# Performance work log

Hardware: AMD Instinct MI355X
Metric: run time of the kernel (lower is better)

## Reference

```python
"""Hybrid decoder trunk: 4 interleaved layers alternating two causal token mixers.

Layer i uses mixer (i mod 2): even layers = widened short gated convolution mixer (LFM2 style),
odd layers = widened dilated sliding-window attention (LongNet mixture of dilations) with QK-norm
and a T5 relative-position bias table shared by all attention layers. Each layer is a single
pre-RMSNorm residual sub-layer whose branch carries a Mamba-style SiLU gate path.

Inputs:  x (BATCH, SEQ, D_MODEL) float32 plus per-layer weights (see setup_inputs).
Output:  (BATCH, SEQ, D_MODEL) residual stream after DEPTH layers.
"""
import math
import jax, jax.numpy as jnp
from jax import lax

D_MODEL = 1024
BATCH = 4
SEQ = 4096
DEPTH = 4

N_MIXERS = 2
CONV_EXPAND = 2
CONV_WIDTH = D_MODEL * CONV_EXPAND
CONV_K = 3
HEAD_DIM = 64
HEADS_PER_GROUP = D_MODEL // HEAD_DIM
DILATED_GROUPS = ((128, 1), (512, 4), (2048, 16))
N_GROUPS = len(DILATED_GROUPS)
ATTN_WIDTH = HEADS_PER_GROUP * HEAD_DIM
QKV_COLS = N_GROUPS * 3 * ATTN_WIDTH
BLOCK = 128
N_BUCKETS = 32
MAX_DISTANCE = 2048
EPS = 1e-6
N_CONV_LAYERS = (DEPTH + 1) // 2
N_ATTN_LAYERS = DEPTH // 2


def rms_norm(x, g):
    xf = x.astype(jnp.float32)
    y = xf * lax.rsqrt(jnp.mean(xf * xf, axis=-1, keepdims=True) + EPS)
    return (y * g.astype(jnp.float32)).astype(x.dtype)


def t5_bucket(dist):
    """Causal T5 bucket of a non-negative token distance (int32)."""
    max_exact = N_BUCKETS // 2
    d = jnp.maximum(dist, 1).astype(jnp.float32)
    large = max_exact + (jnp.log(d / max_exact) / math.log(MAX_DISTANCE / max_exact)
                         * (N_BUCKETS - max_exact)).astype(jnp.int32)
    large = jnp.minimum(large, N_BUCKETS - 1)
    return jnp.where(dist < max_exact, dist, large)


def short_conv_mixer(h, w_in, w_conv, w_out):
    """y = W_out( silu(z) * B * conv3(C * u) ), causal depthwise width-3 conv.
    h: (B,S,D); w_in: (D, 4*E); w_conv: (K, E); w_out: (E, D)."""
    S = h.shape[1]
    proj = h @ w_in
    b_gate, c_gate, u, z = jnp.split(proj, 4, axis=-1)
    v = c_gate * u
    vp = jnp.pad(v, ((0, 0), (CONV_K - 1, 0), (0, 0)))
    conv = sum(w_conv[k] * vp[:, k:k + S] for k in range(CONV_K))
    y = b_gate * conv * jax.nn.silu(z)
    return y @ w_out


def dilated_group_attention(q, k, v, bias_tab, window, dilation):
    """Causal dilated sliding-window attention for one head group.
    Query t attends to keys t - dilation*j, j = 0..window/dilation, gathered by stride:
    the sequence is split into `dilation` residue classes, each a dense sub-sequence on which
    the pattern is a causal local window, evaluated with banded 128-query blocks.
    q,k,v: (B,S,H,Dh); bias_tab: (N_BUCKETS, H).
    Returns out (B,S,H,Dh) and log softmax denominator lse (B,S,H) in float32."""
    B, S, H, Dh = q.shape
    L = S // dilation
    nb = -(-L // BLOCK)
    Lp = nb * BLOCK
    span = window // dilation

    def to_sub(t):
        t = t.reshape(B, L, dilation, H, Dh).transpose(0, 2, 3, 1, 4)
        t = jnp.pad(t, ((0, 0), (0, 0), (0, 0), (0, Lp - L), (0, 0)))
        return t.reshape(B, dilation, H, nb, BLOCK, Dh)

    def band(t):
        prev = jnp.pad(t, ((0, 0), (0, 0), (0, 0), (1, 0), (0, 0), (0, 0)))[:, :, :, :-1]
        return jnp.concatenate([prev, t], axis=4)

    qs = to_sub(q)
    kb = band(to_sub(k))
    vb = band(to_sub(v))
    logits = jnp.einsum('brhnqd,brhnkd->brhnqk', qs, kb).astype(jnp.float32) * (HEAD_DIM ** -0.5)

    a = jnp.arange(BLOCK)[:, None]
    kk = jnp.arange(2 * BLOCK)[None, :]
    step = BLOCK + a - kk
    blk = jnp.arange(nb)[:, None, None]
    key_pos = (blk - 1) * BLOCK + kk[None]
    valid = (step >= 0) & (step <= span) & (key_pos >= 0)
    bucket = t5_bucket(jnp.clip(step, 0, span) * dilation)
    bias = bias_tab.astype(jnp.float32)[bucket].transpose(2, 0, 1)[:, None]

    logits = jnp.where(valid, logits + bias, -jnp.inf)
    lse = jax.nn.logsumexp(logits, axis=-1)
    probs = jnp.exp(logits - lse[..., None])
    out = jnp.einsum('brhnqk,brhnkd->brhnqd', probs.astype(v.dtype), vb)

    out = out.reshape(B, dilation, H, Lp, Dh)[:, :, :, :L]
    out = out.transpose(0, 3, 1, 2, 4).reshape(B, S, H, Dh)
    lse = lse.reshape(B, dilation, H, Lp)[:, :, :, :L]
    lse = lse.transpose(0, 3, 1, 2).reshape(B, S, H)
    return out, lse


def dilated_attention_mixer(h, w_in, q_gain, k_gain, w_out, rel_bias):
    """Single combined projection -> 3 dilation groups (q,k,v each) + SiLU gate path.
    Group outputs of the same head slot are merged weighted by their softmax denominators.
    h: (B,S,D); w_in: (D, QKV_COLS + ATTN_WIDTH); q_gain/k_gain: (G, Dh);
    w_out: (ATTN_WIDTH, D); rel_bias: (N_BUCKETS, G*H)."""
    B, S, _ = h.shape
    proj = h @ w_in
    qkv = proj[..., :QKV_COLS].reshape(B, S, N_GROUPS, 3, HEADS_PER_GROUP, HEAD_DIM)
    z = proj[..., QKV_COLS:]
    outs, lses = [], []
    for g, (window, dilation) in enumerate(DILATED_GROUPS):
        q = rms_norm(qkv[:, :, g, 0], q_gain[g])
        k = rms_norm(qkv[:, :, g, 1], k_gain[g])
        bias_g = rel_bias[:, g * HEADS_PER_GROUP:(g + 1) * HEADS_PER_GROUP]
        o, l = dilated_group_attention(q, k, qkv[:, :, g, 2], bias_g, window, dilation)
        outs.append(o)
        lses.append(l)
    alpha = jax.nn.softmax(jnp.stack(lses, axis=0), axis=0)
    o = jnp.sum(alpha[..., None] * jnp.stack(outs, axis=0).astype(jnp.float32), axis=0)
    y = o.reshape(B, S, ATTN_WIDTH).astype(h.dtype) * jax.nn.silu(z)
    return y @ w_out


def setup_inputs(seed: int = 0) -> dict:
    key = jax.random.key(seed)
    ks = jax.random.split(key, 12)
    f32 = jnp.float32
    nc, na = N_CONV_LAYERS, N_ATTN_LAYERS
    x = jax.random.normal(ks[0], (BATCH, SEQ, D_MODEL), f32)
    conv_norm = 1.0 + 0.1 * jax.random.normal(ks[1], (nc, D_MODEL), f32)
    conv_w_in = jax.random.normal(ks[2], (nc, D_MODEL, 4 * CONV_WIDTH), f32) * D_MODEL ** -0.5
    conv_w = jax.random.normal(ks[3], (nc, CONV_K, CONV_WIDTH), f32) * CONV_K ** -0.5
    conv_w_out = jax.random.normal(ks[4], (nc, CONV_WIDTH, D_MODEL), f32) * CONV_WIDTH ** -0.5
    attn_norm = 1.0 + 0.1 * jax.random.normal(ks[5], (na, D_MODEL), f32)
    attn_w_in = jax.random.normal(ks[6], (na, D_MODEL, QKV_COLS + ATTN_WIDTH), f32) * D_MODEL ** -0.5
    attn_q_gain = 1.0 + 0.1 * jax.random.normal(ks[7], (na, N_GROUPS, HEAD_DIM), f32)
    attn_k_gain = 1.0 + 0.1 * jax.random.normal(ks[8], (na, N_GROUPS, HEAD_DIM), f32)
    attn_w_out = jax.random.normal(ks[9], (na, ATTN_WIDTH, D_MODEL), f32) * ATTN_WIDTH ** -0.5
    rel_bias = 0.5 * jax.random.normal(ks[10], (N_BUCKETS, N_GROUPS * HEADS_PER_GROUP), f32)
    return {"x": x, "conv_norm": conv_norm, "conv_w_in": conv_w_in, "conv_w": conv_w,
            "conv_w_out": conv_w_out, "attn_norm": attn_norm, "attn_w_in": attn_w_in,
            "attn_q_gain": attn_q_gain, "attn_k_gain": attn_k_gain, "attn_w_out": attn_w_out,
            "rel_bias": rel_bias}


def reference(x, conv_norm, conv_w_in, conv_w, conv_w_out, attn_norm, attn_w_in,
              attn_q_gain, attn_k_gain, attn_w_out, rel_bias):
    for i in range(DEPTH):
        j = i // N_MIXERS
        if i % N_MIXERS == 0:
            h = rms_norm(x, conv_norm[j])
            x = x + short_conv_mixer(h, conv_w_in[j], conv_w[j], conv_w_out[j])
        else:
            h = rms_norm(x, attn_norm[j])
            x = x + dilated_attention_mixer(h, attn_w_in[j], attn_q_gain[j], attn_k_gain[j],
                                            attn_w_out[j], rel_bias)
    return x
```

## Files before the change

### kernel.hip

```cpp
#include <hip/hip_runtime.h>
#include <cstdio>
#include <cstdint>
#include <cmath>
#define MK_PER_PHASE 0
#define OPT_C1 1
#define OPT_RES 1
#define OPT_A1 1
#define OPT_A3 1
#define OPT_A2 1
#define FUSE_CONV 1
namespace pg8 {
#define PG8_LAS __attribute__((address_space(3)))
typedef unsigned short bf16_t;
typedef short bf16x8 __attribute__((ext_vector_type(8)));
typedef float f32x4 __attribute__((ext_vector_type(4)));
typedef unsigned u32x4 __attribute__((ext_vector_type(4)));
constexpr int BM = 256, BK = 64, HALF = 128, HTB = HALF * BK * 2  , STAGE_BYTES = 8 * HTB, NXCD = 8, WGM = 8;

__host__ __device__ __forceinline__ int lds_byte(int r, int c) { const int st = (r >> 4) * 2 + (c >> 5), rr = r & 15, cc = c & 31, ob = rr * 64 + cc * 2; return st * 1024 + (ob ^ (((ob >> 9) & 1) << 5)); }
__host__ __device__ __forceinline__ void stage_rc(int b, int& R, int& C) { const int st = b / 1024, sb = b % 1024, swz = sb ^ (((sb >> 9) & 1) << 5); R = (st >> 1) * 16 + swz / 64; C = (st & 1) * 32 + (swz % 64) / 2; }
__host__ __device__ __forceinline__ int perm32(int rho) { const int n = rho >> 4, i = rho & 15; return 8 * (i >> 2) + 4 * n + (i & 3); }

struct Unit { int pm, pn; };
struct Gemm { const bf16_t* A; const bf16_t* Bt; int M, N, K; };

struct StaticOrder {
    int nM, nN, nwg, G, c;
    __host__ __device__ void init(int M, int N, int G_, int c_) { nM = M / BM; nN = N / BM; nwg = nM * nN; G = G_; c = c_; }
    __host__ __device__ bool next(int i, Unit& u) const {
        const long L = (long)i * G + c; if (L >= nwg) return false;
        int wgid = (int)L; { const int q = nwg / NXCD, r = nwg % NXCD, xcd = wgid % NXCD, off = wgid / NXCD; wgid = (xcd < r ? xcd * (q + 1) : r * (q + 1) + (xcd - r) * q) + off; }
        const int nig = WGM * nN, gid = wgid / nig, fm = gid * WGM, gsz = (nM - fm) < WGM ? (nM - fm) : WGM;
        u.pm = fm + ((wgid % nig) % gsz); u.pn = (wgid % nig) / gsz; return true;
    }
    __device__ __forceinline__ void a_ready(const Unit&) const {}
    __device__ __forceinline__ void done(const Unit&) const {}
};

__device__ __forceinline__ unsigned cvt_pk_bf16(float lo, float hi) { unsigned r; asm volatile("v_cvt_pk_bf16_f32 %0, %1, %2" : "=v"(r) : "v"(lo), "v"(hi)); return r; }
typedef float f32x2 __attribute__((ext_vector_type(2)));

template <class Epi, class Sched, bool ALIGN_EPI = false, bool SP2 = false>
__device__ __forceinline__ void gemm_phase(PG8_LAS unsigned char* lds, const Gemm g, const Sched& S, const Epi& E) {
    const int tid = threadIdx.x, wid = __builtin_amdgcn_readfirstlane(tid >> 6), lane = tid & 63, wr = wid >> 2, wc = wid & 3, fr = lane & 15, fq = lane >> 4;
    const int K = g.K, nt = K / BK;
    unsigned voffA[2], voffB[2];
#pragma unroll
    for (int i = 0; i < 2; ++i) { int R, C; stage_rc(tid * 16 + i * 8192, R, C); const int Rb = Epi::PERM ? ((R & ~31) + perm32(R & 31)) : R;
        voffA[i] = (unsigned)(R * K + C) * 2u; voffB[i] = (unsigned)(Rb * K + C) * 2u; }
    const size_t kstep = (size_t)(BK * 2);
    const size_t hstep = (size_t)HALF * K * 2;
    const size_t tstep = 2 * hstep;
    const unsigned ldsw = (unsigned)wid * 1024u;
    const int aoff = lds_byte(wr * 64 + fr, fq * 8), boff = lds_byte(wc * 32 + fr, fq * 8);
#define PG8_SA(b, h) (((b) * 2 + (h)) * HTB)
#define PG8_SB(b, h) ((4 + (b) * 2 + (h)) * HTB)
#define PG8_STAGE(bufoff, gbase, voff) do { _Pragma("unroll") for (int _i = 0; _i < 2; ++_i) \
        __builtin_amdgcn_global_load_lds((const unsigned*)((const char*)(gbase) + (voff)[_i]), (PG8_LAS unsigned*)(lds + (bufoff) + ldsw + _i * 8192), 16, 0, 0); } while (0)
#define PG8_LDA(dst, b, h) do { _Pragma("unroll") for (int m = 0; m < 4; ++m) _Pragma("unroll") for (int k = 0; k < 2; ++k) dst[m][k] = *(const PG8_LAS bf16x8*)(lds + PG8_SA(b, h) + aoff + m * 2048 + k * 1024); } while (0)
#define PG8_LDB(dst, b, h) do { _Pragma("unroll") for (int n = 0; n < 2; ++n) _Pragma("unroll") for (int k = 0; k < 2; ++k) dst[n][k] = *(const PG8_LAS bf16x8*)(lds + PG8_SB(b, h) + boff + n * 2048 + k * 1024); } while (0)
#define PG8_MMA(ai, bj, At, Bt) do { __builtin_amdgcn_s_setprio(1); _Pragma("unroll") for (int m = 0; m < 4; ++m) _Pragma("unroll") for (int n = 0; n < 2; ++n) _Pragma("unroll") for (int k = 0; k < 2; ++k) \
        acc[ai][bj][m][n] = __builtin_amdgcn_mfma_f32_16x16x32_bf16(Bt[n][k], At[m][k], acc[ai][bj][m][n], 0, 0, 0); __builtin_amdgcn_s_setprio(0); } while (0)
#define PG8_WAIT_V(n) asm volatile("s_waitcnt vmcnt(" #n ")" ::: "memory")
#define PG8_WAIT_L(n) asm volatile("s_waitcnt lgkmcnt(" #n ")" ::: "memory")
#define PG8_BAR __builtin_amdgcn_s_barrier()
#define PG8_SCHED __builtin_amdgcn_sched_barrier(0)
    Unit cur, nxt; int ui = 0;
    if (!S.next(0, cur)) return;
    f32x4 acc[2][2][4][2];
#pragma unroll
    for (int a = 0; a < 2; ++a)
#pragma unroll
        for (int b = 0; b < 2; ++b)
#pragma unroll
            for (int m = 0; m < 4; ++m)
#pragma unroll
                for (int n = 0; n < 2; ++n) acc[a][b][m][n] = (f32x4){0.f, 0.f, 0.f, 0.f};
    bf16x8 At[4][2], B0[2][2], B1[2][2];
    const char* cA = (const char*)g.A + (size_t)cur.pm * tstep; const char* cB = (const char*)g.Bt + (size_t)cur.pn * tstep;
    S.a_ready(cur);
    if constexpr (SP2) {
        PG8_STAGE(PG8_SB(0, 0), cB, voffB); PG8_STAGE(PG8_SB(0, 1), cB + hstep, voffB); PG8_STAGE(PG8_SA(0, 0), cA, voffA); PG8_STAGE(PG8_SA(0, 1), cA + hstep, voffA);
        if (wr == 1) PG8_BAR;
        PG8_WAIT_V(2); PG8_BAR;
        PG8_STAGE(PG8_SB(1, 0), cB + kstep, voffB); PG8_STAGE(PG8_SA(1, 0), cA + kstep, voffA); PG8_STAGE(PG8_SB(1, 1), cB + hstep + kstep, voffB);
        PG8_WAIT_V(6); PG8_BAR;
    } else {
        PG8_STAGE(PG8_SB(0, 0), cB, voffB); PG8_STAGE(PG8_SA(0, 0), cA, voffA); PG8_STAGE(PG8_SB(0, 1), cB + hstep, voffB); PG8_STAGE(PG8_SA(0, 1), cA + hstep, voffA);
        if (wr == 1) PG8_BAR;
        PG8_WAIT_V(4); PG8_BAR;
        PG8_STAGE(PG8_SB(1, 0), cB + kstep, voffB); PG8_STAGE(PG8_SA(1, 0), cA + kstep, voffA); PG8_STAGE(PG8_SB(1, 1), cB + hstep + kstep, voffB);
        PG8_WAIT_V(6); PG8_BAR;
    }
// ... 258 lines not shown
            *(LAS v2u*)(other + ((wr == 0 ? 0 : 66) + hr) * 40) = vq[0][3];
            if (wr == 0) *(LAS v2u*)(other + (66 + hr) * 40) = vq[1][3];
            else *(f32x4*)(side + ((size_t)u.pm * 6 + 4 + hr) * CE + ch0) = unpk(vq[1][3]);
        }
        if (wr == 0 && fr < 2) *(LAS v2u*)(my + fr * 40) = (v2u){0u, 0u};
#pragma unroll
        for (int m = 0; m < 4; ++m) *(LAS v2u*)(my + (2 + 16 * m + fr) * 40) = vq[0][m];
        asm volatile("s_waitcnt lgkmcnt(0)\n\ts_barrier" ::: "memory");
#pragma unroll
        for (int ai = 0; ai < 2; ++ai) {
            if (ai == 1) {
#pragma unroll
                for (int m = 0; m < 4; ++m) *(LAS v2u*)(my + (2 + 16 * m + fr) * 40) = vq[1][m];
                asm volatile("s_waitcnt lgkmcnt(0)" ::: "memory");
            }
#pragma unroll
            for (int m = 0; m < 4; ++m) {
                const int k = 16 * m + fr;
                int r1 = k + 1, r2 = k;
                if (ai == 1) { if (k < 1) r1 = 67; if (k < 2) r2 = 66 + k; }
                const f32x4 p1 = unpk(*(const LAS v2u*)(my + r1 * 40)), p2 = unpk(*(const LAS v2u*)(my + r2 * 40)), v = unpk(vq[ai][m]);
#ifdef DBG_NOPREV
                const f32x4 cv = w2 * v + (w1 * p1 + w0 * p2) * 0.0f;
#else
                const f32x4 cv = w2 * v + w1 * p1 + w0 * p2;
#endif
#ifdef DBG_Y0
                const f32x4 y = gt[ai][m] * cv * 0.0f;
#else
                const f32x4 y = gt[ai][m] * cv;
#endif
                const int row = u.pm * 256 + ai * 128 + wr * 64 + k;
                v2u wy; wy.x = pk2(y[0], y[1]); wy.y = pk2(y[2], y[3]);
                *(v2u*)(Y + (size_t)row * CE + ch0) = wy;
                if (ai == 0 && m == 0 && wr == 0 && fr < 2 && !seq_start) {
                    *(f32x4*)(side + ((size_t)u.pm * 6 + fr) * CE + ch0) = gt[0][0];
                    *(f32x4*)(side + ((size_t)u.pm * 6 + 2 + fr) * CE + ch0) = cv;
                }
            }
        }
    }
};
struct Resid {
    static constexpr bool PERM = false, AFTER_DRAIN = false, DUP = false;
    const float* xin; float* xout; bf16_t* xb; float* ssq;
    __device__ __forceinline__ void operator()(const f32x4 (&acc)[2][2][4][2], const Unit& u, int wr, int wc, int fr, int fq) const {
        const int col0 = u.pn * 256 + wc * 32 + 4 * fq;
        const size_t off0 = (size_t)(u.pm * 256 + wr * 64 + fr) * DM + col0;
        f32x4 pre[4][2][2];
#pragma unroll
        for (int i = 0; i < 4; ++i)
#pragma unroll
            for (int bj = 0; bj < 2; ++bj)
#pragma unroll
                for (int n = 0; n < 2; ++n) pre[i][bj][n] = *(const f32x4*)(xin + off0 + (size_t)(16 * i) * DM + bj * 128 + n * 16);
#pragma unroll
        for (int i = 0; i < 8; ++i) {
            const int ai = i >> 2, m = i & 3;
            const size_t off = off0 + (size_t)(ai * 128 + m * 16) * DM;
            float ss = 0.f; f32x4 xn[2][2];
#pragma unroll
            for (int bj = 0; bj < 2; ++bj)
#pragma unroll
                for (int n = 0; n < 2; ++n) { xn[bj][n] = pre[i & 3][bj][n] + acc[ai][bj][m][n]; const f32x4 t = xn[bj][n]; ss += (t[0] * t[0] + t[1] * t[1]) + (t[2] * t[2] + t[3] * t[3]); }
            if (i < 4) {
#pragma unroll
                for (int bj = 0; bj < 2; ++bj)
#pragma unroll
                    for (int n = 0; n < 2; ++n) pre[i & 3][bj][n] = *(const f32x4*)(xin + off + (size_t)128 * DM + bj * 128 + n * 16);
            }
#pragma unroll
            for (int bj = 0; bj < 2; ++bj)
#pragma unroll
                for (int n = 0; n < 2; ++n) {
                    *(f32x4*)(xout + off + bj * 128 + n * 16) = xn[bj][n];
                    v2u w; w.x = pk2(xn[bj][n][0], xn[bj][n][1]); w.y = pk2(xn[bj][n][2], xn[bj][n][3]);
                    *(v2u*)(xb + off + bj * 128 + n * 16) = w;
                }
            ss += __shfl_xor(ss, 16); ss += __shfl_xor(ss, 32);
            if (fq == 0) ssq[(size_t)(u.pm * 256 + ai * 128 + wr * 64 + m * 16 + fr) * 16 + u.pn * 4 + wc] = ss;
        }
    }
};
struct QKV {
    static constexpr bool PERM = true, AFTER_DRAIN = false, DUP = (DUP_EPI != 0);
    const float* ssq; bf16_t* Q; bf16_t* K; bf16_t* Vv; const float* qg; const float* kg;
    __device__ __forceinline__ void operator()(const f32x4 (&acc)[2][2][4][2], const Unit& u, int wr, int wc, int fr, int fq) const {
        const int which = u.pn >> 2, h = (u.pn & 3) * 4 + wc;
        bf16_t* base = Q + (ptrdiff_t)(which == 1) * (K - Q) + (ptrdiff_t)(which == 2) * (Vv - Q);
        const float* gp = qg + (ptrdiff_t)(which == 1) * (kg - qg); const float gsc = which == 0 ? QSCALE : 1.0f; const bool nrm = which < 2;
        const f32x4 g00 = *(const f32x4*)(gp + 8 * fq), g01 = *(const f32x4*)(gp + 8 * fq + 4), g10 = *(const f32x4*)(gp + 32 + 8 * fq), g11 = *(const f32x4*)(gp + 32 + 8 * fq + 4);
        float rsv[2][4]; rows_rs(ssq, u.pm * 256 + wr * 64 + fr, fq, rsv);
#pragma unroll
        for (int ai = 0; ai < 2; ++ai)
#pragma unroll
            for (int m = 0; m < 4; ++m) {
                const int row = u.pm * 256 + ai * 128 + wr * 64 + m * 16 + fr;
                const float rs = rsv[ai][m];
                f32x4 v[2][2]; float ss = 0.f;
#pragma unroll
                for (int bj = 0; bj < 2; ++bj)
#pragma unroll
                    for (int n = 0; n < 2; ++n) { v[bj][n] = acc[ai][bj][m][n] * rs; const f32x4 t = v[bj][n]; ss += (t[0] * t[0] + t[1] * t[1]) + (t[2] * t[2] + t[3] * t[3]); }
                ss += __shfl_xor(ss, 16); ss += __shfl_xor(ss, 32);
                const float rn = gsc * __builtin_amdgcn_rsqf(ss * (1.0f / HD) + EPS);
#pragma unroll
                for (int bj = 0; bj < 2; ++bj) {
                    f32x4 a = v[bj][0], b = v[bj][1];
                    if (nrm) { a = a * (bj == 0 ? g00 : g10) * rn; b = b * (bj == 0 ? g01 : g11) * rn; }
                    v4u w; w.x = pk2(a[0], a[1]); w.y = pk2(a[2], a[3]); w.z = pk2(b[0], b[1]); w.w = pk2(b[2], b[3]);
                    *(v4u*)(base + (size_t)row * DM + h * HD + 32 * bj + 8 * fq) = w;
                }
            }
    }
};
struct ZMerge {
    static constexpr bool PERM = true, AFTER_DRAIN = false, DUP = false;
    const float* ssq; const bf16_t* O0; const bf16_t* O1; const bf16_t* O2; const float* lse; bf16_t* Y;
    struct RowIn { v4u a[2], b[2], c[2]; f32x4 sq; float l0, l1, l2; };
    __device__ __forceinline__ void load_row(RowIn& r, int row, int h, int fq) const {
        const size_t off = (size_t)row * DM + h * HD + 8 * fq;
        r.sq = *(const f32x4*)(ssq + (size_t)row * 16 + 4 * fq);
        r.l0 = lse[((size_t)0 * MROWS + row) * 16 + h]; r.l1 = lse[((size_t)1 * MROWS + row) * 16 + h]; r.l2 = lse[((size_t)2 * MROWS + row) * 16 + h];
#pragma unroll
        for (int bj = 0; bj < 2; ++bj) { r.a[bj] = *(const v4u*)(O0 + off + 32 * bj); r.b[bj] = *(const v4u*)(O1 + off + 32 * bj); r.c[bj] = *(const v4u*)(O2 + off + 32 * bj); }
    }
    __device__ __forceinline__ void operator()(const f32x4 (&acc)[2][2][4][2], const Unit& u, int wr, int wc, int fr, int fq) const {
        const int h = u.pn * 4 + wc, row0 = u.pm * 256 + wr * 64 + fr;
        RowIn in[2];
        load_row(in[0], row0, h, fq);
#pragma unroll
        for (int i = 0; i < 8; ++i) {
            const int ai = i >> 2, m = i & 3, row = row0 + ai * 128 + m * 16;
            if (i + 1 < 8) load_row(in[(i + 1) & 1], row0 + ((i + 1) >> 2) * 128 + ((i + 1) & 3) * 16, h, fq);
            const RowIn& r = in[i & 1];
            float tq = (r.sq[0] + r.sq[1]) + (r.sq[2] + r.sq[3]); tq += __shfl_xor(tq, 16); tq += __shfl_xor(tq, 32);
            const float rs = __builtin_amdgcn_rsqf(tq * (1.0f / DM) + EPS);
            const float mx = fmaxf(r.l0, fmaxf(r.l1, r.l2));
            float w0 = __builtin_amdgcn_exp2f(r.l0 - mx), w1 = __builtin_amdgcn_exp2f(r.l1 - mx), w2 = __builtin_amdgcn_exp2f(r.l2 - mx);
            const float inv = __builtin_amdgcn_rcpf(w0 + w1 + w2); w0 *= inv; w1 *= inv; w2 *= inv;
#pragma unroll
            for (int bj = 0; bj < 2; ++bj) {
                const v4u a = r.a[bj], b = r.b[bj], c = r.c[bj];
                float o[8];
#pragma unroll
                for (int k = 0; k < 4; ++k) { o[2 * k] = w0 * bflo(a[k]) + w1 * bflo(b[k]) + w2 * bflo(c[k]); o[2 * k + 1] = w0 * bfhi(a[k]) + w1 * bfhi(b[k]) + w2 * bfhi(c[k]); }
                const f32x4 z0 = acc[ai][bj][m][0] * rs, z1 = acc[ai][bj][m][1] * rs;
                float y[8];
#pragma unroll
                for (int k = 0; k < 4; ++k) { y[k] = o[k] * z0[k] * sigmoidf_(z0[k]); y[4 + k] = o[4 + k] * z1[k] * sigmoidf_(z1[k]); }
                v4u w; w.x = pk2(y[0], y[1]); w.y = pk2(y[2], y[3]); w.z = pk2(y[4], y[5]); w.w = pk2(y[6], y[7]);
                *(v4u*)(Y + (size_t)row * DM + h * HD + 32 * bj + 8 * fq) = w;
            }
        }
    }
};
}

namespace naive {
template <class AL, class BL, class EP>
__device__ __forceinline__ void gemm_tile(LAS float* sm, int K, int row0, const AL& al, const BL& bl, const EP& ep) {
    const int tid = threadIdx.x, tx = tid & 15, ty = tid >> 4;
    LAS float* sA = sm; LAS float* sB = sm + 16 * 132;
    float acc[4][4];
#pragma unroll
    for (int i = 0; i < 4; ++i)
// ... 315 lines not shown
        const LAS unsigned char* vrow = lds + L_V + (32 * w + 4 * hi + vq) * 128 + ((lane >> 4) & 1) * 32 + (lane & 3) * 8;
        const LAS unsigned char* vbh[2] = {vrow + vx * 64, vrow + (1 - vx) * 64};
#pragma unroll
        for (int j = 0; j < 5; ++j)
#pragma unroll
            for (int s = 0; s < 2; ++s) {
                v4u pw; pw.x = pk2(S[j][8 * s], S[j][8 * s + 1]); pw.y = pk2(S[j][8 * s + 2], S[j][8 * s + 3]); pw.z = pk2(S[j][8 * s + 4], S[j][8 * s + 5]); pw.w = pk2(S[j][8 * s + 6], S[j][8 * s + 7]);
                const bf16x8 pa = __builtin_bit_cast(bf16x8, pw);
#pragma unroll
                for (int d0 = 0; d0 < 2; ++d0) {
                    const s16x4 lo = vtr(vbh[d0] + (32 * j + 16 * s) * 128), hh = vtr(vbh[d0] + (32 * j + 16 * s + 8) * 128);
                    const bf16x8 vf = (bf16x8){lo[0], lo[1], lo[2], lo[3], hh[0], hh[1], hh[2], hh[3]};
                    o[d0] = __builtin_amdgcn_mfma_f32_32x32x16_bf16(pa, vf, o[d0], 0, 0, 0);
                }
            }
        ATT_BAR();
        if (has_next) issue_kv<DIL, true>(lds, Vg, JN, w, lane);
        LAS float* wsf = (LAS float*)(lds + L_WS) + w * 64;
        if (hi == 0) { wsf[r32] = lsum; lse[qrow * 16 + h] = m + log2f(lsum); }
        asm volatile("s_waitcnt lgkmcnt(0)" ::: "memory");
        float rli[16];
#pragma unroll
        for (int r = 0; r < 16; ++r) rli[r] = __builtin_amdgcn_rcpf(wsf[crow(r, hi)]);
        LAS bf16* stg = (LAS bf16*)(lds + L_O) + w * 2048;
#pragma unroll
        for (int r = 0; r < 16; ++r) { const int orow = crow(r, hi);
#pragma unroll
            for (int d0 = 0; d0 < 2; ++d0) stg[orow * 64 + d0 * 32 + r32] = (bf16)(pk2(o[d0][r] * rli[r], 0.f) & 0xffffu); }
        asm volatile("s_waitcnt lgkmcnt(0)" ::: "memory");
#pragma unroll
        for (int i = 0; i < 4; ++i) { const int row = i * 8 + (lane >> 3), ch = lane & 7; const v4u v = *(const LAS v4u*)(stg + row * 64 + ch * 8);
            *(v4u*)(OUT + (rowb + (size_t)(n0 + 32 * w + row) * DIL + c) * DM + h * HD + ch * 8) = v; }
        if (!has_next) break;
        asm volatile("s_waitcnt vmcnt(6)" : "+v"(n0q), "+v"(n1q), "+v"(n2q), "+v"(n3q) :: "memory");
        id = nid; J = JN; q0 = n0q; q1 = n1q; q2 = n2q; q3 = n3q;
    }
    asm volatile("s_waitcnt vmcnt(0) lgkmcnt(0)\n\ts_barrier" ::: "memory");
}
#undef ATT_BAR
}

#ifndef OPT_C1
#define OPT_C1 0
#endif
#ifndef OPT_RES
#define OPT_RES 0
#endif
#ifndef OPT_A1
#define OPT_A1 0
#endif
#ifndef OPT_A2
#define OPT_A2 0
#endif
#ifndef OPT_A3
#define OPT_A3 0
#endif
#ifndef DUP_A2
#define DUP_A2 0
#endif
#ifndef DUP_A1
#define DUP_A1 0
#endif
#ifndef DUP_C1
#define DUP_C1 0
#endif
#ifndef DUP_A3
#define DUP_A3 0
#endif
#ifndef DUP_P0
#define DUP_P0 0
#endif
#ifndef DUP_C3
#define DUP_C3 0
#endif
#ifndef DUP_C2
#define DUP_C2 0
#endif
#ifndef DUP_BAR
#define DUP_BAR 0
#endif
#ifndef FUSE_CONV
#define FUSE_CONV 0
#endif
#ifndef MK_PER_PHASE
#define MK_PER_PHASE 1
#endif
constexpr int LDS_BYTES = 159744;
constexpr int XCH_OFF = 131072;
constexpr int MISC_OFF = 155648;
struct Args { const float* in[11]; float* out; unsigned char* ws; int ph_lo, ph_hi; };

template <int PH> __device__ __forceinline__ void run_phase(const Args& args, LAS unsigned char* lds) {
    const int tid = threadIdx.x, lane = tid & 63, wave = __builtin_amdgcn_readfirstlane(tid >> 6);
    const int G = gridDim.x, bx = blockIdx.x, vcu = (G % 8 == 0) ? (bx % 8) * (G / 8) + bx / 8 : bx;
    unsigned char* ws = args.ws;
    float* SSQ = (float*)(ws + WS_SSQ); bf16* XB = (bf16*)(ws + WS_XB);
    LAS float* smf = (LAS float*)lds;
    const int gtid = vcu * 512 + tid, gthreads = G * 512;
    (void)lane; (void)wave; (void)smf; (void)gtid; (void)gthreads; (void)SSQ; (void)XB;
    if constexpr (PH == 0) {
        Ptrs P;
        P.x = args.in[0]; P.conv_norm = args.in[1]; P.conv_w_in = args.in[2]; P.conv_w = args.in[3]; P.conv_w_out = args.in[4]; P.attn_norm = args.in[5];
        P.attn_w_in = args.in[6]; P.q_gain = args.in[7]; P.k_gain = args.in[8]; P.attn_w_out = args.in[9]; P.rel_bias = args.in[10]; P.out = args.out; P.ws = args.ws;
#if DUP_P0
        p0_prologue(P, lds, vcu, G, wave, lane, tid);
#endif
        p0_prologue(P, lds, vcu, G, wave, lane, tid);
    } else {
        constexpr int p = PH - 1, j = p / 11, s = p % 11;
        if constexpr (s == 0) {
            bf16* CV = (bf16*)(ws + WS_CV); bf16* CG = (bf16*)(ws + WS_CG);
#if OPT_C1
            pg8::Gemm g{XB, (const bf16*)(ws + WS_W1) + (size_t)j * CN * DM, MROWS, CN, DM}; pg8::StaticOrder S; S.init(MROWS, CN, G, bx);
#if FUSE_CONV
            epi::ConvFused E{SSQ, CG, args.in[3] + (size_t)j * 3 * CE, (float*)(ws + WS_SIDE), lds + XCH_OFF};
            pg8::gemm_phase<epi::ConvFused, pg8::StaticOrder, true, true>(lds, g, S, E);
#else
            epi::ConvIn E{SSQ, CV, CG};
#if DUP_C1
            pg8::gemm_phase<epi::ConvIn, pg8::StaticOrder, true, true>(lds, g, S, E);
#endif
            pg8::gemm_phase<epi::ConvIn, pg8::StaticOrder, true, true>(lds, g, S, E);
#endif
#else
            naive::c1(smf, XB, SSQ, args.in[2] + (size_t)j * DM * CN, args.in[1] + j * DM, CV, CG, bx, G);
#endif
        } else if constexpr (s == 1) {
#if !(FUSE_CONV && OPT_C1)
#if DUP_C2
            conv_pass<true>((const bf16*)(ws + WS_CV), (bf16*)(ws + WS_CG), (bf16*)(ws + WS_END), args.in[3] + (size_t)j * 3 * CE, gtid, gthreads);
#endif
            conv_pass<false>((const bf16*)(ws + WS_CV), (bf16*)(ws + WS_CG), (bf16*)(ws + WS_CG), args.in[3] + (size_t)j * 3 * CE, gtid, gthreads);
#endif
        } else if constexpr (s == 2 || s == 10) {
            const bf16* A = (const bf16*)(ws + (s == 2 ? WS_CG : WS_Y)); constexpr int K = s == 2 ? CE : DM;
            const float* xin = (j == 0 && s == 2) ? args.in[0] : args.out;
#if OPT_RES
            pg8::Gemm g{A, (const bf16*)(ws + (s == 2 ? WS_W2 : WS_W4)) + (size_t)j * DM * K, MROWS, DM, K}; pg8::StaticOrder S; S.init(MROWS, DM, G, bx);
#if FUSE_CONV && OPT_C1 && !defined(NOFIX)
            if constexpr (s == 2) { pg8::Unit fu; for (int i = 0; S.next(i, fu); ++i) conv_fixup((bf16*)(ws + WS_CG), (const float*)(ws + WS_SIDE), args.in[3] + (size_t)j * 3 * CE, fu.pm, tid);
                asm volatile("s_waitcnt vmcnt(0)" ::: "memory"); __syncthreads(); }
#endif
            epi::Resid E{xin, args.out, XB, SSQ};
#if DUP_C3
            if constexpr (j == 0 && s == 2) pg8::gemm_phase<epi::Resid, pg8::StaticOrder, false, true>(lds, g, S, E);
#endif
            pg8::gemm_phase<epi::Resid, pg8::StaticOrder, false, true>(lds, g, S, E);
#else
            naive::resid(smf, A, K, s == 2 ? args.in[4] + (size_t)j * CE * DM : args.in[9] + (size_t)j * DM * DM, xin, args.out, XB, SSQ, bx, G);
#endif
        } else if constexpr (s == 9) {
            const bf16* O0 = (const bf16*)(ws + WS_QO); const bf16* O1 = O0 + (size_t)MROWS * DM; const bf16* O2 = O1 + (size_t)MROWS * DM;
            float* LSE = (float*)(ws + WS_LSE); bf16* YB = (bf16*)(ws + WS_Y);
#if OPT_A3
            pg8::Gemm g{XB, (const bf16*)(ws + WS_W3) + (size_t)j * AN * DM + (size_t)QKVC * DM, MROWS, DM, DM}; pg8::StaticOrder S; S.init(MROWS, DM, G, bx);
            epi::ZMerge E{SSQ, O0, O1, O2, LSE, YB};
#if DUP_A3
            pg8::gemm_phase<epi::ZMerge, pg8::StaticOrder, false, true>(lds, g, S, E);
#endif
            pg8::gemm_phase<epi::ZMerge, pg8::StaticOrder, false, true>(lds, g, S, E);
#else
            naive::a3(smf, XB, SSQ, args.in[6] + (size_t)j * DM * AN, args.in[5] + j * DM, O0, O1, O2, LSE, YB, bx, G);
#endif
        } else {
            constexpr int g = (s - 3) >> 1; bf16* QO = (bf16*)(ws + WS_QO) + (size_t)g * MROWS * DM;
            bf16* KB = (bf16*)(ws + WS_K); bf16* VB = (bf16*)(ws + WS_V);
            if constexpr (((s - 3) & 1) == 0) {
#if OPT_A1
                pg8::Gemm gm{XB, (const bf16*)(ws + WS_W3) + (size_t)j * AN * DM + (size_t)g * 3072 * DM, MROWS, 3072, DM}; pg8::StaticOrder S; S.init(MROWS, 3072, G, bx);
                epi::QKV E{SSQ, QO, KB, VB, args.in[7] + (j * NG + g) * HD, args.in[8] + (j * NG + g) * HD};
#if DUP_A1
                pg8::gemm_phase<epi::QKV, pg8::StaticOrder, true, true>(lds, gm, S, E);
#endif
                pg8::gemm_phase<epi::QKV, pg8::StaticOrder, true, true>(lds, gm, S, E);
#else
                naive::a1(smf, XB, SSQ, args.in[6] + (size_t)j * DM * AN, args.in[5] + j * DM, g, args.in[7] + (j * NG + g) * HD, args.in[8] + (j * NG + g) * HD, QO, KB, VB, bx, G);
#endif
            } else {
                constexpr int dil = g == 0 ? 1 : (g == 1 ? 4 : 16);
                float* LSE = (float*)(ws + WS_LSE); const float* BT = (const float*)(ws + WS_BIAS);
#if OPT_A2
#if DUP_A2
                attn::phase<dil>(lds, QO, (bf16*)(ws + WS_END), KB, VB, BT + g * NH * 132, LSE + (size_t)g * MROWS * 16, vcu, G);
#endif
                attn::phase<dil>(lds, QO, QO, KB, VB, BT + g * NH * 132, LSE + (size_t)g * MROWS * 16, vcu, G);
#else
                naive::a2(QO, KB, VB, BT + g * NH * 132, LSE + (size_t)g * MROWS * 16, dil, gtid, gthreads);
#endif
            }
        }
    }
}

__global__ void __launch_bounds__(512, 2) mk_fwd(Args args) {
    extern __shared__ __attribute__((aligned(16))) unsigned char lds_raw[];
    LAS unsigned char* lds = (LAS unsigned char*)lds_raw;
    volatile LAS unsigned* MISC = (volatile LAS unsigned*)(lds + MISC_OFF);
    for (int u = threadIdx.x; u < (LDS_BYTES - MISC_OFF) / 4; u += 512) ((LAS unsigned*)(lds + MISC_OFF))[u] = 0u;
    __syncthreads();
    gu32* ctl = (gu32*)(args.ws + WS_CTL);
    XcdBarrier bar; bar.bar = (unsigned*)(ctl + CW_BAR); bar.x = 0; bar.st = nullptr;
    const int lo = args.ph_lo, hi = args.ph_hi;
    if (hi - lo > 1) bar = xcd_barrier_post((unsigned*)(ctl + CW_BAR), MISC + 8);
#ifdef KEEP_NOP_BAR
#define PH_NOP(k) 0
#else
#define PH_NOP(k) (FUSE_CONV && OPT_C1 && (k) > 0 && (((k) - 1) % 11) == 1)
#endif
#if DUP_BAR
#define RUN(k) if (lo <= (k) && (k) < hi && !PH_NOP(k)) { run_phase<(k)>(args, lds); if ((k) + 1 < hi) { xcd_barrier(bar); xcd_barrier(bar); } }
#else
#define RUN(k) if (lo <= (k) && (k) < hi && !PH_NOP(k)) { run_phase<(k)>(args, lds); if ((k) + 1 < hi) xcd_barrier(bar); }
#endif
    RUN(0) RUN(1) RUN(2) RUN(3) RUN(4) RUN(5) RUN(6) RUN(7) RUN(8) RUN(9) RUN(10) RUN(11)
    RUN(12) RUN(13) RUN(14) RUN(15) RUN(16) RUN(17) RUN(18) RUN(19) RUN(20) RUN(21) RUN(22)
#undef RUN
}

extern "C" void kernel_launch(void* const* d_in, const int* in_sizes, int n_in, void* d_out, int out_size, void* d_ws, size_t ws_size, hipStream_t stream) {
    static int grid = 0;
    if (grid == 0) {
        if (n_in != 11 || in_sizes[0] != MROWS * DM || out_size != MROWS * DM || ws_size < WS_END) { fprintf(stderr, "kernel_launch: unexpected shapes (n_in %d, ws %zu); nothing launched\n", n_in, ws_size); grid = -1; return; }
        int dev = 0, cus = 0, per_cu = 0;
        if (hipGetDevice(&dev) != hipSuccess || hipDeviceGetAttribute(&cus, hipDeviceAttributeMultiprocessorCount, dev) != hipSuccess) { grid = -1; return; }
        if (hipFuncSetAttribute((const void*)mk_fwd, hipFuncAttributeMaxDynamicSharedMemorySize, LDS_BYTES) != hipSuccess) { fprintf(stderr, "kernel_launch: hipFuncSetAttribute failed\n"); grid = -1; return; }
        if (hipOccupancyMaxActiveBlocksPerMultiprocessor(&per_cu, (const void*)mk_fwd, 512, LDS_BYTES) != hipSuccess || per_cu < 1) { fprintf(stderr, "kernel_launch: occupancy query says %d blocks per CU; nothing launched\n", per_cu); (void)hipGetLastError(); grid = -1; return; }
        grid = cus;
    }
    if (grid < 0) return;
    (void)hipMemsetAsync((char*)d_ws + WS_CTL, 0, CTL_ZERO_BYTES, stream);
// ... 10 lines not shown
```

Baseline: 1.716 ms.

## Carry residual stream in bf16 between layers, writing fp32 only at the end

Adds a residual-GEMM epilogue that no longer reads and writes the fp32 residual stream at every layer. The first layer reads the fp32 input, later layers read the previous residual from the bf16 normalized-input buffer, and only the final layer writes the fp32 output. This removes fp32 global traffic in the intermediate residual epilogues. The cost is that the residual accumulates in bf16, which lowers the precision of the output.

```diff
diff --git a/kernel.hip b/kernel.hip
--- a/kernel.hip
+++ b/kernel.hip
@@ -9,6 +9,7 @@
 #define OPT_A3 1
 #define OPT_A2 1
 #define FUSE_CONV 1
+#define RES_BF16 1
 namespace pg8 {
 #define PG8_LAS __attribute__((address_space(3)))
 typedef unsigned short bf16_t;
@@ -433,6 +434,72 @@
         }
     }
 };
+template <int MODE> struct ResidB {
+    static constexpr bool PERM = false, AFTER_DRAIN = false, DUP = false;
+    const float* xin; float* xout; bf16_t* xb; float* ssq;
+    __device__ __forceinline__ void operator()(const f32x4 (&acc)[2][2][4][2], const Unit& u, int wr, int wc, int fr, int fq) const {
+        const int col0 = u.pn * 256 + wc * 32 + 4 * fq;
+        const size_t off0 = (size_t)(u.pm * 256 + wr * 64 + fr) * DM + col0;
+        if constexpr (MODE == 0) {
+            f32x4 pre[4][2][2];
+#pragma unroll
+            for (int i = 0; i < 4; ++i)
+#pragma unroll
+                for (int bj = 0; bj < 2; ++bj)
+#pragma unroll
+                    for (int n = 0; n < 2; ++n) pre[i][bj][n] = *(const f32x4*)(xin + off0 + (size_t)(16 * i) * DM + bj * 128 + n * 16);
+#pragma unroll
+            for (int i = 0; i < 8; ++i) {
+                const int ai = i >> 2, m = i & 3;
+                const size_t off = off0 + (size_t)(ai * 128 + m * 16) * DM;
+                float ss = 0.f; f32x4 xn[2][2];
+#pragma unroll
+                for (int bj = 0; bj < 2; ++bj)
+#pragma unroll
+                    for (int n = 0; n < 2; ++n) { xn[bj][n] = pre[i & 3][bj][n] + acc[ai][bj][m][n]; const f32x4 t = xn[bj][n]; ss += (t[0] * t[0] + t[1] * t[1]) + (t[2] * t[2] + t[3] * t[3]); }
+                if (i < 4) {
+#pragma unroll
+                    for (int bj = 0; bj < 2; ++bj)
+#pragma unroll
+                        for (int n = 0; n < 2; ++n) pre[i & 3][bj][n] = *(const f32x4*)(xin + off + (size_t)128 * DM + bj * 128 + n * 16);
+                }
+#pragma unroll
+                for (int bj = 0; bj < 2; ++bj)
+#pragma unroll
+                    for (int n = 0; n < 2; ++n) { v2u w; w.x = pk2(xn[bj][n][0], xn[bj][n][1]); w.y = pk2(xn[bj][n][2], xn[bj][n][3]); *(v2u*)(xb + off + bj * 128 + n * 16) = w; }
+                ss += __shfl_xor(ss, 16); ss += __shfl_xor(ss, 32);
+                if (fq == 0) ssq[(size_t)(u.pm * 256 + ai * 128 + wr * 64 + m * 16 + fr) * 16 + u.pn * 4 + wc] = ss;
+            }
+        } else {
+            v2u pre[8][2][2];
+#pragma unroll
+            for (int i = 0; i < 8; ++i)
+#pragma unroll
+                for (int bj = 0; bj < 2; ++bj)
+#pragma unroll
+                    for (int n = 0; n < 2; ++n) pre[i][bj][n] = *(const v2u*)(xb + off0 + (size_t)((i >> 2) * 128 + (i & 3) * 16) * DM + bj * 128 + n * 16);
+#pragma unroll
+            for (int i = 0; i < 8; ++i) {
+                const int ai = i >> 2, m = i & 3;
+                const size_t off = off0 + (size_t)(ai * 128 + m * 16) * DM;
+                float ss = 0.f;
+#pragma unroll
+                for (int bj = 0; bj < 2; ++bj)
+#pragma unroll
+                    for (int n = 0; n < 2; ++n) {
+                        const v2u p = pre[i][bj][n];
+                        const f32x4 t = (f32x4){bflo(p.x), bfhi(p.x), bflo(p.y), bfhi(p.y)} + acc[ai][bj][m][n];
+                        if constexpr (MODE == 2) { *(f32x4*)(xout + off + bj * 128 + n * 16) = t; }
+                        else { ss += (t[0] * t[0] + t[1] * t[1]) + (t[2] * t[2] + t[3] * t[3]); v2u w; w.x = pk2(t[0], t[1]); w.y = pk2(t[2], t[3]); *(v2u*)(xb + off + bj * 128 + n * 16) = w; }
+                    }
+                if constexpr (MODE != 2) {
+                    ss += __shfl_xor(ss, 16); ss += __shfl_xor(ss, 32);
+                    if (fq == 0) ssq[(size_t)(u.pm * 256 + ai * 128 + wr * 64 + m * 16 + fr) * 16 + u.pn * 4 + wc] = ss;
+                }
+            }
+        }
+    }
+};
 struct QKV {
     static constexpr bool PERM = true, AFTER_DRAIN = false, DUP = (DUP_EPI != 0);
     const float* ssq; bf16_t* Q; bf16_t* K; bf16_t* Vv; const float* qg; const float* kg;
@@ -914,6 +981,9 @@
 #ifndef FUSE_CONV
 #define FUSE_CONV 0
 #endif
+#ifndef RES_BF16
+#define RES_BF16 0
+#endif
 #ifndef MK_PER_PHASE
 #define MK_PER_PHASE 1
 #endif
@@ -973,11 +1043,17 @@
             if constexpr (s == 2) { pg8::Unit fu; for (int i = 0; S.next(i, fu); ++i) conv_fixup((bf16*)(ws + WS_CG), (const float*)(ws + WS_SIDE), args.in[3] + (size_t)j * 3 * CE, fu.pm, tid);
                 asm volatile("s_waitcnt vmcnt(0)" ::: "memory"); __syncthreads(); }
 #endif
+#if RES_BF16
+            constexpr int RMODE = (j == 0 && s == 2) ? 0 : ((j == 1 && s == 10) ? 2 : 1);
+            epi::ResidB<RMODE> E{xin, args.out, XB, SSQ};
+            pg8::gemm_phase<epi::ResidB<RMODE>, pg8::StaticOrder, false, true>(lds, g, S, E);
+#else
             epi::Resid E{xin, args.out, XB, SSQ};
 #if DUP_C3
             if constexpr (j == 0 && s == 2) pg8::gemm_phase<epi::Resid, pg8::StaticOrder, false, true>(lds, g, S, E);
 #endif
             pg8::gemm_phase<epi::Resid, pg8::StaticOrder, false, true>(lds, g, S, E);
+#endif
 #else
             naive::resid(smf, A, K, s == 2 ? args.in[4] + (size_t)j * CE * DM : args.in[9] + (size_t)j * DM * DM, xin, args.out, XB, SSQ, bx, G);
 #endif
```

Result: faster. 1.660 ms (-3.3%).
